# Performance work log

Measured on AMD Instinct MI355X. Metric: run time of the kernel, lower is better.

Reference implementation:

```python
import jax, jax.numpy as jnp
from jax import lax

D_MODEL = 1024
BATCH = 16
SEQ = 2048
DEPTH = 1

MEM_LEN = 256
EPS = 1e-6
NEG_INF = -1e30
CONV_WIDTH = 512
CONV_KERNEL = 31
NSA_HEADS = 8
HEAD_DIM = 64
NSA_WIDTH = NSA_HEADS * HEAD_DIM
NSA_KV_GROUPS = 2
HEADS_PER_GROUP = NSA_HEADS // NSA_KV_GROUPS
KV_WIDTH = NSA_KV_GROUPS * HEAD_DIM
MIX_WIDTH = CONV_WIDTH + NSA_WIDTH
ROT_DIM = HEAD_DIM // 4
ROPE_THETA = 500000.0
CMP_BLOCK = 32
CMP_STRIDE = 16
CMP_HIDDEN = 128
SEL_BLOCK = 64
N_SELECT = 16
N_LOCAL_SEL = 2
FORCED_SCORE = 1e9
WINDOW = 512
WIN_Q_BLOCK = 128
SEL_Q_CHUNK = 32
MEM_HEADS = 4
MEM_HEAD_DIM = D_MODEL // MEM_HEADS
PEER_HEADS = 8
PEER_KEYS = 128
PEER_EXPERTS = PEER_KEYS * PEER_KEYS
PEER_QDIM = 256
PEER_HALF = PEER_QDIM // 2
PEER_TOPK = 16
PEER_TOKEN_CHUNK = 128
IN_SIZES = [CONV_WIDTH, CONV_WIDTH, NSA_WIDTH,
            KV_WIDTH, KV_WIDTH, KV_WIDTH, KV_WIDTH, KV_WIDTH, KV_WIDTH,
            3 * NSA_HEADS]
IN_COLS = sum(IN_SIZES)
IN_SPLITS = [sum(IN_SIZES[:i + 1]) for i in range(len(IN_SIZES) - 1)]


def rmsnorm(x, g):
    xf = x.astype(jnp.float32)
    y = xf * lax.rsqrt(jnp.mean(xf * xf, axis=-1, keepdims=True) + EPS)
    return (y * g.astype(jnp.float32)).astype(x.dtype)


def layernorm(x, g, b):
    xf = x.astype(jnp.float32)
    mu = jnp.mean(xf, axis=-1, keepdims=True)
    var = jnp.mean(jnp.square(xf - mu), axis=-1, keepdims=True)
    y = (xf - mu) * lax.rsqrt(var + EPS) * g.astype(jnp.float32) + b.astype(jnp.float32)
    return y.astype(x.dtype)


def masked_softmax(s, mask):
    s = jnp.where(mask, s.astype(jnp.float32), NEG_INF)
    return jax.nn.softmax(s, axis=-1) * mask


def partial_rope(x, positions):
    half = ROT_DIM // 2
    inv = ROPE_THETA ** (-(jnp.arange(half, dtype=jnp.float32) * 2.0 / ROT_DIM))
    ang = positions.astype(jnp.float32)[..., None] * inv
    cos = jnp.cos(ang)[:, :, None, :]
    sin = jnp.sin(ang)[:, :, None, :]
    xr = x[..., :ROT_DIM].astype(jnp.float32)
    x1, x2 = xr[..., :half], xr[..., half:]
    rot = jnp.concatenate([x1 * cos - x2 * sin, x2 * cos + x1 * sin], axis=-1).astype(x.dtype)
    return jnp.concatenate([rot, x[..., ROT_DIM:]], axis=-1)


def conformer_conv(a, b, w_dw, b_dw, ln_g, ln_b):
    u = a * jax.nn.sigmoid(b)
    y = lax.conv_general_dilated(
        u, w_dw[:, None, :], window_strides=(1,), padding=[(CONV_KERNEL - 1, 0)],
        dimension_numbers=('NWC', 'WIO', 'NWC'), feature_group_count=CONV_WIDTH)
    y = layernorm(y + b_dw, ln_g, ln_b)
    return jax.nn.silu(y)


def compress_tokens(kv, pos_emb, w1, b1, w2, b2):
    B, T, G, dh = kv.shape
    n_cmp = (T - CMP_BLOCK) // CMP_STRIDE + 1
    idx = jnp.arange(n_cmp)[:, None] * CMP_STRIDE + jnp.arange(CMP_BLOCK)[None, :]
    blk = kv[:, idx] + pos_emb[:, None, :]
    blk = blk.transpose(0, 1, 3, 2, 4).reshape(B, n_cmp, G, CMP_BLOCK * dh)
    hdn = jax.nn.gelu(blk @ w1 + b1)
    return hdn @ w2 + b2


def nsa_mixer(q, k_c, v_c, k_s, v_s, k_w, v_w, gate_logits, positions,
              cmp_pos, cmp_w1, cmp_b1, cmp_w2, cmp_b2):
    B, T = q.shape[:2]
    G, Hg, dh = NSA_KV_GROUPS, HEADS_PER_GROUP, HEAD_DIM
    scale = dh ** -0.5
    t_idx = jnp.arange(T)
    kvr = lambda t: t.reshape(B, T, G, dh)
    k_c, v_c, k_s, v_s, k_w, v_w = map(kvr, (k_c, v_c, k_s, v_s, k_w, v_w))

    qg = q.reshape(B, T, G, Hg, dh)
    kc = compress_tokens(k_c, cmp_pos[0], cmp_w1[0], cmp_b1[0], cmp_w2[0], cmp_b2[0])
    vc = compress_tokens(v_c, cmp_pos[1], cmp_w1[1], cmp_b1[1], cmp_w2[1], cmp_b2[1])
    n_cmp = kc.shape[1]
    c_start = jnp.arange(n_cmp) * CMP_STRIDE
    s_c = jnp.einsum('btghd,bcgd->bghtc', qg, kc) * scale
    p_c = masked_softmax(s_c, (c_start + CMP_BLOCK - 1)[None, :] <= t_idx[:, None])
    o_cmp = jnp.einsum('bghtc,bcgd->btghd', p_c.astype(vc.dtype), vc)

    n_blk = T // SEL_BLOCK
    s_start = jnp.arange(n_blk) * SEL_BLOCK
    overlap = ((c_start[:, None] <= s_start[None, :] + SEL_BLOCK - 1)
               & (c_start[:, None] + CMP_BLOCK - 1 >= s_start[None, :])).astype(jnp.float32)
    imp = jnp.einsum('bghtc,cs->bgts', p_c, overlap)
    cur = t_idx // SEL_BLOCK
    blk = jnp.arange(n_blk)
    valid = blk[None, :] <= cur[:, None]
    dist = cur[:, None] - blk[None, :]
    forced = (blk[None, :] == 0) | ((dist >= 0) & (dist < N_LOCAL_SEL))
    imp = jnp.where(forced, FORCED_SCORE, jnp.where(valid, imp, -1.0))
    n_sel = min(N_SELECT, n_blk)
    _, sel_idx = lax.top_k(imp, n_sel)

    q_r = partial_rope(q.reshape(B, T, NSA_HEADS, dh), positions).reshape(B, T, G, Hg, dh)
    k_s = partial_rope(k_s, positions)
    k_w = partial_rope(k_w, positions)

    k_blocks = k_s.reshape(B, n_blk, SEL_BLOCK, G, dh).transpose(0, 3, 1, 2, 4)
    v_blocks = v_s.reshape(B, n_blk, SEL_BLOCK, G, dh).transpose(0, 3, 1, 2, 4)
    b_ix = jnp.arange(B)[:, None, None, None]
    g_ix = jnp.arange(G)[None, :, None, None]
    n_keys_sel = n_sel * SEL_BLOCK

    def sel_chunk(ci):
        s0 = ci * SEL_Q_CHUNK
        qc = lax.dynamic_slice_in_dim(q_r, s0, SEL_Q_CHUNK, axis=1)
        ic = lax.dynamic_slice_in_dim(sel_idx, s0, SEL_Q_CHUNK, axis=2)
        kg = k_blocks[b_ix, g_ix, ic].reshape(B, G, SEL_Q_CHUNK, n_keys_sel, dh)
        vg = v_blocks[b_ix, g_ix, ic].reshape(B, G, SEL_Q_CHUNK, n_keys_sel, dh)
        kpos = (ic[..., None] * SEL_BLOCK + jnp.arange(SEL_BLOCK)).reshape(B, G, SEL_Q_CHUNK, n_keys_sel)
        qpos = s0 + jnp.arange(SEL_Q_CHUNK)
        s = jnp.einsum('bqghd,bgqkd->bghqk', qc, kg) * scale
        p = masked_softmax(s, (kpos <= qpos[None, None, :, None])[:, :, None])
        return jnp.einsum('bghqk,bgqkd->bqghd', p.astype(vg.dtype), vg)

    o_slc = lax.map(sel_chunk, jnp.arange(T // SEL_Q_CHUNK))
    o_slc = jnp.moveaxis(o_slc, 0, 1).reshape(B, T, G, Hg, dh)

    k_pad = jnp.pad(k_w, ((0, 0), (WINDOW, 0), (0, 0), (0, 0)))
    v_pad = jnp.pad(v_w, ((0, 0), (WINDOW, 0), (0, 0), (0, 0)))
    band = WINDOW + WIN_Q_BLOCK

    def win_block(bi):
        s0 = bi * WIN_Q_BLOCK
        qb = lax.dynamic_slice_in_dim(q_r, s0, WIN_Q_BLOCK, axis=1)
        kb = lax.dynamic_slice_in_dim(k_pad, s0, band, axis=1)
        vb = lax.dynamic_slice_in_dim(v_pad, s0, band, axis=1)
        kpos = s0 - WINDOW + jnp.arange(band)
        qpos = s0 + jnp.arange(WIN_Q_BLOCK)
        mask = ((kpos[None, :] <= qpos[:, None]) & (kpos[None, :] > qpos[:, None] - WINDOW)
                & (kpos[None, :] >= 0))
        s = jnp.einsum('bqghd,bkgd->bghqk', qb, kb) * scale
        p = masked_softmax(s, mask)
        return jnp.einsum('bghqk,bkgd->bqghd', p.astype(vb.dtype), vb)

    o_win = lax.map(win_block, jnp.arange(T // WIN_Q_BLOCK))
    o_win = jnp.moveaxis(o_win, 0, 1).reshape(B, T, G, Hg, dh)

    g = jax.nn.sigmoid(gate_logits).reshape(B, T, G, Hg, 3)
    out = g[..., 0:1] * o_cmp + g[..., 1:2] * o_slc + g[..., 2:3] * o_win
    return out.reshape(B, T, NSA_WIDTH)


def memory_attention(hn, mem_n, w_q, w_k, w_v, w_o):
    B, T, D = hn.shape
    M = mem_n.shape[1]
    q = (hn @ w_q).reshape(B, T, MEM_HEADS, MEM_HEAD_DIM)
    k = (mem_n @ w_k).reshape(B, M, MEM_HEADS, MEM_HEAD_DIM)
    v = (mem_n @ w_v).reshape(B, M, MEM_HEADS, MEM_HEAD_DIM)
    s = jnp.einsum('bthd,bmhd->bhtm', q, k).astype(jnp.float32) * (MEM_HEAD_DIM ** -0.5)
    p = jax.nn.softmax(s, axis=-1).astype(v.dtype)
    o = jnp.einsum('bhtm,bmhd->bthd', p, v).reshape(B, T, D)
    return o @ w_o


def peer(hn, w_q, sub_keys, u_emb, v_emb):
    B, T, D = hn.shape
    q = (hn @ w_q).reshape(B, T, PEER_HEADS, 2, PEER_HALF)
    s = jnp.einsum('bthpd,hpkd->bthpk', q, sub_keys).astype(jnp.float32)
    s_top, i_top = lax.top_k(s, PEER_TOPK)
    cand = s_top[..., 0, :, None] + s_top[..., 1, None, :]
    cand_idx = i_top[..., 0, :, None] * PEER_KEYS + i_top[..., 1, None, :]
    n_cand = PEER_TOPK * PEER_TOPK
    best, pos = lax.top_k(cand.reshape(B, T, PEER_HEADS, n_cand), PEER_TOPK)
    experts = jnp.take_along_axis(cand_idx.reshape(B, T, PEER_HEADS, n_cand), pos, axis=-1)
    gates = jax.nn.softmax(best, axis=-1).astype(hn.dtype)
    n_tok = B * T
    n_ret = PEER_HEADS * PEER_TOPK
    xs = hn.reshape(n_tok // PEER_TOKEN_CHUNK, PEER_TOKEN_CHUNK, D)
    es = experts.reshape(n_tok // PEER_TOKEN_CHUNK, PEER_TOKEN_CHUNK, n_ret)
    gs = gates.reshape(n_tok // PEER_TOKEN_CHUNK, PEER_TOKEN_CHUNK, n_ret)

    def chunk(args):
        xc, ec, gc = args
        u = u_emb[ec]
        a = jax.nn.gelu(jnp.einsum('nd,nkd->nk', xc, u))
        return jnp.einsum('nk,nkd->nd', gc * a, v_emb[ec])

    y = lax.map(chunk, (xs, es, gs))
    return y.reshape(B, T, D)


def setup_inputs(seed: int = 0) -> dict:
    key = jax.random.key(seed)
    ks = jax.random.split(key, 32)
    L, D = DEPTH, D_MODEL
    nrm = lambda k, shape, sc: jax.random.normal(k, shape, jnp.float32) * sc
    gain = lambda k, shape: 1.0 + 0.02 * jax.random.normal(k, shape, jnp.float32)
    return {
        "x": nrm(ks[0], (BATCH, SEQ, D), 1.0),
        "mem": nrm(ks[1], (BATCH, MEM_LEN, D), 1.0),
        "positions": jnp.broadcast_to(jnp.arange(SEQ, dtype=jnp.int32), (BATCH, SEQ)),
        "mix_norm_g": gain(ks[2], (L, D)),
        "w_in": nrm(ks[3], (L, D, IN_COLS), D ** -0.5),
        "conv_dw_w": nrm(ks[4], (L, CONV_KERNEL, CONV_WIDTH), CONV_KERNEL ** -0.5),
        "conv_dw_b": nrm(ks[5], (L, CONV_WIDTH), 0.02),
        "conv_ln_g": gain(ks[6], (L, CONV_WIDTH)),
        "conv_ln_b": nrm(ks[7], (L, CONV_WIDTH), 0.02),
        "cmp_pos": nrm(ks[8], (L, 2, CMP_BLOCK, HEAD_DIM), 0.02),
        "cmp_w1": nrm(ks[9], (L, 2, CMP_BLOCK * HEAD_DIM, CMP_HIDDEN), (CMP_BLOCK * HEAD_DIM) ** -0.5),
        "cmp_b1": nrm(ks[10], (L, 2, CMP_HIDDEN), 0.02),
# ... rest of the reference not shown
```

## Files before the change

### kernel.hip

```cpp
#include <hip/hip_runtime.h>
#include <hip/hip_bf16.h>
#include <hip/hip_cooperative_groups.h>
#include <cstdio>
#include <cstdint>
namespace cg = cooperative_groups;

#ifndef COOP_MODE
#define COOP_MODE 1
#endif

typedef __attribute__((ext_vector_type(8))) short bf16x8;
typedef __attribute__((ext_vector_type(4))) short bf16x4;
typedef __attribute__((ext_vector_type(4))) float f32x4;
typedef unsigned short u16;

#define DEVI __device__ __forceinline__

constexpr int Bn = 16, T = 2048, D = 1024, NTOK = Bn * T, LDP = 2336;
constexpr int C_Q = 1024, C_KC = 1536, C_VC = 1664, C_KS = 1792, C_VS = 1920, C_KW = 2048, C_VW = 2176, C_GATE = 2304;
constexpr int SMEM_BYTES = 73728;
constexpr int LDA = 1088;
constexpr int LDHF = 1056;
constexpr int LDPQ = 2112;
constexpr int LDW1 = 2112;
// ... 533 lines not shown
        ps += pv;
        s[qt][kt][r] = pv;
      }
    l[qt] = l[qt] * alpha + ps;
#pragma unroll
    for (int dt = 0; dt < DH / 16; ++dt) o[qt][dt] *= alpha;
#pragma unroll
    for (int kk = 0; kk < 2; ++kk) {
      union { bf16x8 v; unsigned u[4]; } cv;
      cv.u[0] = pack2(s[qt][2 * kk][0], s[qt][2 * kk][1]);
      cv.u[1] = pack2(s[qt][2 * kk][2], s[qt][2 * kk][3]);
      cv.u[2] = pack2(s[qt][2 * kk + 1][0], s[qt][2 * kk + 1][1]);
      cv.u[3] = pack2(s[qt][2 * kk + 1][2], s[qt][2 * kk + 1][3]);
      pb[qt][kk] = cv.v;
    }
  }
#pragma unroll
  for (int dt = 0; dt < DH / 16; ++dt) {
#pragma unroll
    for (int kk = 0; kk < 2; ++kk) {
      union { bf16x8 v; uint2 h[2]; } cv;
      cv.h[0] = *(const uint2*)(sVt + (16 * dt + col) * LDV + 32 * kk + 4 * quad);
      cv.h[1] = *(const uint2*)(sVt + (16 * dt + col) * LDV + 32 * kk + 16 + 4 * quad);
#pragma unroll
      for (int qt = 0; qt < NQ; ++qt) o[qt][dt] = mfma16(cv.v, pb[qt][kk], o[qt][dt]);
    }
  }
}

DEVI void phase_nsa(const Params& p, unsigned char* smem) {
  u16* sK = (u16*)smem;
  u16* sVt = (u16*)(smem + 18432);
  float* impH = (float*)(smem + 35840);
  float* impT = (float*)(smem + 52736);
  unsigned* selm = (unsigned*)(smem + 56960);
  const float c2 = 0.125f * 1.4426950408889634f;
#pragma unroll 1
  for (int tile = blockIdx.x; tile < 2048; tile += gridDim.x) {
    const int tid = launder(threadIdx.x), lane = tid & 63, w = tid >> 6, col = lane & 15, quad = lane >> 4;
    const int qtile = 63 - (tile >> 5), bg = tile & 31, b = bg >> 1, g = bg & 1, q0 = qtile * 32;
    const int h = g * 4 + w;
    __syncthreads();
    if (tid < 32) selm[tid] = 0u;
    {
      const u16* kcp = p.kc + (size_t)bg * 128 * 64;
      const u16* vcp = p.vcT + (size_t)bg * 64 * 128;
#pragma unroll
      for (int i = 0; i < 4; ++i) {
        const int c = tid + 256 * i;
        const int row = c >> 3, ch = (c & 7) << 3;
        *(uint4*)(sK + row * 72 + ch) = *(const uint4*)(kcp + row * 64 + ch);
        const int row2 = c >> 4, ch2 = (c & 15) << 3;
        *(uint4*)(sVt + row2 * 136 + ch2) = *(const uint4*)(vcp + row2 * 128 + ch2);
      }
    }
    bf16x8 qf[2][2];
    float gate[2][3];
    int tq[2];
#pragma unroll
    for (int qt = 0; qt < 2; ++qt) {
      const int t = q0 + 16 * qt + col;
      tq[qt] = t;
      const size_t tok = (size_t)b * T + t;
      const u16* qp = p.proj + tok * LDP + C_Q + h * 64 + 8 * quad;
      qf[qt][0] = *(const bf16x8*)qp;
      qf[qt][1] = *(const bf16x8*)(qp + 32);
#pragma unroll
      for (int br = 0; br < 3; ++br) gate[qt][br] = sigmoidf_(bf2f(p.proj[tok * LDP + C_GATE + h * 3 + br]));
    }
    __syncthreads();

    f32x4 comb[2][4];
    {
      const int srcl = (lane + 48) & 63;
#pragma unroll
      for (int qt = 0; qt < 2; ++qt) {
        f32x4 s[8];
#pragma unroll
        for (int kt = 0; kt < 8; ++kt) {
          s[kt] = f32x4{0.f, 0.f, 0.f, 0.f};
#pragma unroll
          for (int ks = 0; ks < 2; ++ks) {
            const bf16x8 kf = *(const bf16x8*)(sK + (16 * kt + col) * 72 + 32 * ks + 8 * quad);
            s[kt] = mfma16(kf, qf[qt][ks], s[kt]);
          }
        }
        const int t = tq[qt];
        float mx = -1e30f;
#pragma unroll
        for (int kt = 0; kt < 8; ++kt)
#pragma unroll
          for (int r = 0; r < 4; ++r) {
            const int c = 16 * kt + 4 * quad + r;
            const bool v = (16 * c + 31) <= t;
            const float sv = v ? s[kt][r] : -1e30f;
            s[kt][r] = sv;
            mx = fmaxf(mx, sv);
          }
        mx = fmaxf(mx, __shfl_xor(mx, 16));
        mx = fmaxf(mx, __shfl_xor(mx, 32));
        float ps = 0.f;
#pragma unroll
        for (int kt = 0; kt < 8; ++kt)
#pragma unroll
          for (int r = 0; r < 4; ++r) {
            const float sv = s[kt][r];
            const float pv = (sv > -1e29f) ? fexp2((sv - mx) * c2) : 0.f;
            ps += pv;
            s[kt][r] = pv;
          }
        ps += __shfl_xor(ps, 16);
        ps += __shfl_xor(ps, 32);
        const float inv = ps > 0.f ? 1.f / ps : 0.f;
#pragma unroll
        for (int kt = 0; kt < 8; ++kt)
#pragma unroll
          for (int r = 0; r < 4; ++r) s[kt][r] *= inv;
        float prev3 = 0.f;
#pragma unroll
        for (int kt = 0; kt < 8; ++kt) {
          const float sum4 = s[kt][0] + s[kt][1] + s[kt][2] + s[kt][3];
          const float xs = __shfl(s[kt][3], srcl);
          const float extra = quad ? xs : prev3;
          prev3 = xs;
          impH[(w * 32 + 16 * qt + col) * 33 + 4 * kt + quad] = sum4 + extra;
        }
        bf16x8 pb[4];
#pragma unroll
        for (int kk = 0; kk < 4; ++kk) {
          union { bf16x8 v; unsigned u[4]; } cv;
          cv.u[0] = pack2(s[2 * kk][0], s[2 * kk][1]);
          cv.u[1] = pack2(s[2 * kk][2], s[2 * kk][3]);
          cv.u[2] = pack2(s[2 * kk + 1][0], s[2 * kk + 1][1]);
          cv.u[3] = pack2(s[2 * kk + 1][2], s[2 * kk + 1][3]);
          pb[kk] = cv.v;
        }
#pragma unroll
        for (int dt = 0; dt < 4; ++dt) {
          f32x4 oc = f32x4{0.f, 0.f, 0.f, 0.f};
#pragma unroll
          for (int kk = 0; kk < 4; ++kk) {
            union { bf16x8 v; uint2 hh[2]; } cv;
            cv.hh[0] = *(const uint2*)(sVt + (16 * dt + col) * 136 + 32 * kk + 4 * quad);
            cv.hh[1] = *(const uint2*)(sVt + (16 * dt + col) * 136 + 32 * kk + 16 + 4 * quad);
            oc = mfma16(cv.v, pb[kk], oc);
          }
          comb[qt][dt] = oc * gate[qt][0];
        }
      }
    }
#pragma unroll
    for (int qt = 0; qt < 2; ++qt) {
      const size_t tok = (size_t)b * T + tq[qt];
      union { bf16x8 v; unsigned u[4]; } own, par, res;
      own.v = qf[qt][0];
#pragma unroll
      for (int j = 0; j < 4; ++j) par.u[j] = (unsigned)__shfl_xor((int)own.u[j], 16);
      const float4 c0 = *(const float4*)(p.rope + tok * 16), c1 = *(const float4*)(p.rope + tok * 16 + 4);
      const float4 s0 = *(const float4*)(p.rope + tok * 16 + 8), s1 = *(const float4*)(p.rope + tok * 16 + 12);
      const float cs[8] = {c0.x, c0.y, c0.z, c0.w, c1.x, c1.y, c1.z, c1.w};
      const float sn[8] = {s0.x, s0.y, s0.z, s0.w, s1.x, s1.y, s1.z, s1.w};
#pragma unroll
      for (int j = 0; j < 4; ++j) {
        const float o0 = __uint_as_float(own.u[j] << 16), o1 = __uint_as_float(own.u[j] & 0xffff0000u);
        const float p0 = __uint_as_float(par.u[j] << 16), p1 = __uint_as_float(par.u[j] & 0xffff0000u);
        const float sg = (quad == 0) ? -1.f : 1.f;
        const float r0 = o0 * cs[2 * j] + sg * p0 * sn[2 * j];
        const float r1 = o1 * cs[2 * j + 1] + sg * p1 * sn[2 * j + 1];
        res.u[j] = (quad < 2) ? pack2(r0, r1) : own.u[j];
      }
      qf[qt][0] = res.v;
    }
    __syncthreads();
#pragma unroll
    for (int i = 0; i < 4; ++i) {
      const int cell = tid + 256 * i;
      const int qi = cell >> 5, s_ = cell & 31;
      const int cur = (q0 + qi) >> 6;
      float v = impH[(0 * 32 + qi) * 33 + s_] + impH[(1 * 32 + qi) * 33 + s_] + impH[(2 * 32 + qi) * 33 + s_] +
                impH[(3 * 32 + qi) * 33 + s_];
      const int dist = cur - s_;
      const bool forced = (s_ == 0) || (dist >= 0 && dist < 2);
      v = forced ? 1e9f : (s_ <= cur ? v : -1.f);
      impT[qi * 33 + s_] = v;
    }
    __syncthreads();
    {
      const int qi = tid >> 3, sub = tid & 7;
      unsigned bits = 0u;
#pragma unroll
      for (int k = 0; k < 4; ++k) {
        const int s_ = sub * 4 + k;
        const float v = impT[qi * 33 + s_];
        int rank = 0;
        for (int s2 = 0; s2 < 32; ++s2) {
          const float v2 = impT[qi * 33 + s2];
          rank += ((v2 > v) || (v2 == v && s2 < s_)) ? 1 : 0;
        }
        if (rank < 16) bits |= 1u << s_;
      }
      atomicOr(&selm[qi], bits);
    }
    __syncthreads();
    unsigned sm[2] = {selm[col], selm[16 + col]};
    unsigned uni = 0u;
#pragma unroll
    for (int i = 0; i < 32; ++i) uni |= selm[i];
    const int kbmax = (q0 + 31) >> 6;
    {
      float m[2] = {-1e30f, -1e30f}, l[2] = {0.f, 0.f};
      f32x4 o[2][4];
#pragma unroll
      for (int qt = 0; qt < 2; ++qt)
#pragma unroll
        for (int dt = 0; dt < 4; ++dt) o[qt][dt] = f32x4{0.f, 0.f, 0.f, 0.f};
      unsigned rem = (kbmax >= 31) ? uni : (uni & ((1u << (kbmax + 1)) - 1u));
      int kb = rem ? (__ffs((int)rem) - 1) : -1;
      uint4 rk0, rk1, rv0, rv1;
      const int lr0 = tid >> 3, lch = (tid & 7) << 3;
#define LOADKV_(kbx, CK, VT)                                                                                         \
      rk0 = *(const uint4*)(p.proj + ((size_t)b * T + (kbx) * 64 + lr0) * LDP + (CK) + g * 64 + lch);                 \
      rk1 = *(const uint4*)(p.proj + ((size_t)b * T + (kbx) * 64 + lr0 + 32) * LDP + (CK) + g * 64 + lch);            \
      rv0 = *(const uint4*)((VT) + ((size_t)bg * 64 + lr0) * LDT + (kbx) * 64 + lch);                                 \
      rv1 = *(const uint4*)((VT) + ((size_t)bg * 64 + lr0 + 32) * LDT + (kbx) * 64 + lch);
#define STOREKV_()                                                                                                   \
      *(uint4*)(sK + lr0 * 72 + lch) = rk0; *(uint4*)(sK + (lr0 + 32) * 72 + lch) = rk1;                              \
      *(uint4*)(sVt + lr0 * 72 + lch) = rv0; *(uint4*)(sVt + (lr0 + 32) * 72 + lch) = rv1;
      if (kb >= 0) { LOADKV_(kb, C_KS, p.vts) }
#pragma unroll 1
      while (kb >= 0) {
        rem &= rem - 1u;
        const int nkb = rem ? (__ffs((int)rem) - 1) : -1;
        __syncthreads();
        STOREKV_()
        if (nkb >= 0) { LOADKV_(nkb, C_KS, p.vts) }
        __syncthreads();
        attn_tile<64, 2, 72, 72>(sK, sVt, qf, o, m, l, c2, lane, [&](int qt, int kl) {
          const int kp = kb * 64 + kl;
          return (((sm[qt] >> kb) & 1u) != 0u) && (kp <= tq[qt]);
        });
        kb = nkb;
      }
#pragma unroll
      for (int qt = 0; qt < 2; ++qt) {
        float lt = l[qt];
        lt += __shfl_xor(lt, 16);
        lt += __shfl_xor(lt, 32);
        const float sc = lt > 0.f ? gate[qt][1] / lt : 0.f;
#pragma unroll
        for (int dt = 0; dt < 4; ++dt) comb[qt][dt] += o[qt][dt] * sc;
      }
    }
    {
      float m[2] = {-1e30f, -1e30f}, l[2] = {0.f, 0.f};
      f32x4 o[2][4];
#pragma unroll
      for (int qt = 0; qt < 2; ++qt)
#pragma unroll
        for (int dt = 0; dt < 4; ++dt) o[qt][dt] = f32x4{0.f, 0.f, 0.f, 0.f};
      const int kblo = (q0 >= 511) ? ((q0 - 511) >> 6) : 0;
      uint4 rk0, rk1, rv0, rv1;
      const int lr0 = tid >> 3, lch = (tid & 7) << 3;
      int kb = kblo;
      LOADKV_(kb, C_KW, p.vtw)
#pragma unroll 1
      while (kb >= 0) {
        const int nkb = (kb < kbmax) ? kb + 1 : -1;
        __syncthreads();
        STOREKV_()
        if (nkb >= 0) { LOADKV_(nkb, C_KW, p.vtw) }
        __syncthreads();
        attn_tile<64, 2, 72, 72>(sK, sVt, qf, o, m, l, c2, lane, [&](int qt, int kl) {
          const int kp = kb * 64 + kl;
          return (kp <= tq[qt]) && (kp > tq[qt] - 512);
        });
        kb = nkb;
      }
#undef LOADKV_
#undef STOREKV_
#pragma unroll
      for (int qt = 0; qt < 2; ++qt) {
        float lt = l[qt];
        lt += __shfl_xor(lt, 16);
        lt += __shfl_xor(lt, 32);
        const float sc = lt > 0.f ? gate[qt][2] / lt : 0.f;
#pragma unroll
        for (int dt = 0; dt < 4; ++dt) comb[qt][dt] += o[qt][dt] * sc;
      }
    }
#pragma unroll
    for (int qt = 0; qt < 2; ++qt) {
      const size_t tok = (size_t)b * T + tq[qt];
#pragma unroll
      for (int dt = 0; dt < 4; ++dt) {
        uint2 pk;
        pk.x = pack2(comb[qt][dt][0], comb[qt][dt][1]);
        pk.y = pack2(comb[qt][dt][2], comb[qt][dt][3]);
        *(uint2*)(p.mix + tok * LDA + 512 + h * 64 + 16 * dt + 4 * quad) = pk;
      }
    }
  }
}

DEVI void phase_resid(const Params& p, unsigned char* smem, const u16* A, const u16* Wt, const float* res, int ldres, float* ssq) {
  u16* sA = (u16*)smem; u16* sB = sA + 128 * 72;
  XCD_TILE_LOOP(idx, 256, 8) {
    GEMM_LANE_VARS
    const int mt = XCD_TILE_MT(idx, 8), nt_ = XCD_TILE_NT(idx, 8);
    const int m0 = mt * 128, n0 = nt_ * 128;
    f32x4 acc[4][4];
    gemm_mainloop<true>(tid, sA, sB, ARow{A, LDA}, Wt, LDA, m0, n0, 16, acc);
#pragma unroll
    for (int mi = 0; mi < 4; ++mi) {
      const int m = m0 + wm * 64 + 16 * mi + col;
      float ss = 0.f;
#pragma unroll
      for (int ni = 0; ni < 4; ++ni) {
        const int n = n0 + wn * 64 + 16 * ni + 4 * quad;
        const f32x4 v = acc[ni][mi];
        const float4 r = *(const float4*)(res + (size_t)m * ldres + n);
        float4 hv;
        hv.x = r.x + v[0]; hv.y = r.y + v[1]; hv.z = r.z + v[2]; hv.w = r.w + v[3];
        ss += hv.x * hv.x + hv.y * hv.y + hv.z * hv.z + hv.w * hv.w;
        *(float4*)(p.h + (size_t)m * LDHF + n) = hv;
        uint2 pk; pk.x = pack2(hv.x, hv.y); pk.y = pack2(hv.z, hv.w);
        *(uint2*)(p.hn + (size_t)m * LDA + n) = pk;
      }
      ss += __shfl_xor(ss, 16);
      ss += __shfl_xor(ss, 32);
      if (quad == 0) atomicAdd(ssq + m, ss);
    }
  }
}

DEVI void phase_scaled(const Params& p, unsigned char* smem, const u16* A, const u16* Wt, int ntn, const float* ssq, u16* outp, int ldo) {
  u16* sA = (u16*)smem; u16* sB = sA + 128 * 72;
  XCD_TILE_LOOP(idx, 256, ntn) {
    GEMM_LANE_VARS
    const int mt = XCD_TILE_MT(idx, ntn), nt_ = XCD_TILE_NT(idx, ntn);
    const int m0 = mt * 128, n0 = nt_ * 128;
    f32x4 acc[4][4];
    gemm_mainloop<true>(tid, sA, sB, ARow{A, LDA}, Wt, LDA, m0, n0, 16, acc);
#pragma unroll
    for (int mi = 0; mi < 4; ++mi) {
      const int m = m0 + wm * 64 + 16 * mi + col;
      const float rstd = rsqrtf(ssq[m] * (1.f / D) + 1e-6f);
#pragma unroll
      for (int ni = 0; ni < 4; ++ni) {
        const int n = n0 + wn * 64 + 16 * ni + 4 * quad;
        const f32x4 v = acc[ni][mi];
        uint2 pk; pk.x = pack2(v[0] * rstd, v[1] * rstd); pk.y = pack2(v[2] * rstd, v[3] * rstd);
        *(uint2*)(outp + (size_t)m * ldo + n) = pk;
      }
    }
  }
}

DEVI void phase_memattn(const Params& p, unsigned char* smem) {
  u16* sK = (u16*)smem;
  u16* sVt = (u16*)(smem + 33792);
  const float c2 = 0.0625f * 1.4426950408889634f;
#pragma unroll 1
  for (int tile = blockIdx.x; tile < 2048; tile += gridDim.x) {
    const int tid = launder(threadIdx.x), lane = tid & 63, w = tid >> 6, col = lane & 15, quad = lane >> 4;
    const int b = tile >> 7, head = (tile >> 5) & 3, q0 = (tile & 31) * 64;
    const size_t tok = (size_t)b * T + q0 + 16 * w + col;
    bf16x8 qf[1][8];
#pragma unroll
    for (int ks = 0; ks < 8; ++ks) qf[0][ks] = *(const bf16x8*)(p.qm + tok * LDA + head * 256 + 32 * ks + 8 * quad);
    float m[1] = {-1e30f}, l[1] = {0.f};
    f32x4 o[1][16];
#pragma unroll
    for (int dt = 0; dt < 16; ++dt) o[0][dt] = f32x4{0.f, 0.f, 0.f, 0.f};
#pragma unroll 1
    for (int kb = 0; kb < 4; ++kb) {
      __syncthreads();
#pragma unroll
      for (int i = 0; i < 8; ++i) {
        const int c = tid + 256 * i;
        const int row = c >> 5, ch = (c & 31) << 3;
        *(uint4*)(sK + row * 264 + ch) = *(const uint4*)(p.memk + ((size_t)b * 256 + kb * 64 + row) * LDA + head * 256 + ch);
      }
      __builtin_amdgcn_sched_barrier(0);
#pragma unroll
      for (int i = 0; i < 8; ++i) {
        const int c = tid + 256 * i;
        const int row2 = c >> 3, ch2 = (c & 7) << 3;
        *(uint4*)(sVt + row2 * 72 + ch2) = *(const uint4*)(p.memvt + ((size_t)(b * 4 + head) * 256 + row2) * 256 + kb * 64 + ch2);
      }
      __syncthreads();
      attn_tile<256, 1, 264, 72>(sK, sVt, qf, o, m, l, c2, lane, [&](int, int) { return true; });
    }
    float lt = l[0];
    lt += __shfl_xor(lt, 16);
    lt += __shfl_xor(lt, 32);
    const float inv = 1.f / lt;
#pragma unroll
    for (int dt = 0; dt < 16; ++dt) {
      uint2 pk;
      pk.x = pack2(o[0][dt][0] * inv, o[0][dt][1] * inv);
      pk.y = pack2(o[0][dt][2] * inv, o[0][dt][3] * inv);
      *(uint2*)(p.mix + tok * LDA + head * 256 + 16 * dt + 4 * quad) = pk;
    }
  }
}

__constant__ unsigned char kCandI[64] = {0,0,0,0,0,0,0,0,0,0,0,0,0,0,0,0, 1,1,1,1,1,1,1,1, 2,2,2,2,2, 3,3,3,3, 4,4,4, 5,5, 6,6, 7,7,
                                          8, 9, 10, 11, 12, 13, 14, 15, 0,0,0,0,0,0,0,0,0,0,0,0,0,0};
__constant__ unsigned char kCandJ[64] = {0,1,2,3,4,5,6,7,8,9,10,11,12,13,14,15, 0,1,2,3,4,5,6,7, 0,1,2,3,4, 0,1,2,3, 0,1,2, 0,1, 0,1, 0,1,
                                          0, 0, 0, 0, 0, 0, 0, 0, 0,0,0,0,0,0,0,0,0,0,0,0,0,0};

DEVI unsigned score_key(float v, int idx) {
  unsigned u = __float_as_uint(v);
  u = (u & 0x80000000u) ? ~u : (u | 0x80000000u);
  return (u & ~127u) | (unsigned)(127 - idx);
}
DEVI float key_score(unsigned k) {
  k &= ~127u;
  const unsigned u = (k & 0x80000000u) ? (k & 0x7fffffffu) : ~k;
  return __uint_as_float(u);
}

DEVI void phase_peer_route(const Params& p, unsigned char* smem) {
  u16* sA = (u16*)smem; u16* sB = sA + 128 * 72;
  unsigned* sScore = (unsigned*)smem;
  unsigned* sTop = (unsigned*)(smem + 36864);
  unsigned* sTmp = (unsigned*)(smem + 53248);
  {
    const int t0_ = launder(threadIdx.x);
    const int gw = (blockIdx.x * 256 + t0_) >> 6, nw = (gridDim.x * 256) >> 6;
    conv_fp8_rows(p.peer_u, p.ub8, p.uscale, 16384, gw, nw, t0_ & 63);
    conv_fp8_rows(p.peer_v, p.vb8, p.vscale, 16384, gw, nw, t0_ & 63);
  }
#pragma unroll 1
  for (int tile = blockIdx.x; tile < 256 * 8; tile += gridDim.x) {
    GEMM_LANE_VARS
    const int mt = tile >> 3, hd = tile & 7;
    const int m0 = mt * 128;
#pragma unroll 1
    for (int ph = 0; ph < 2; ++ph) {
      const int hp = hd * 2 + ph;
      f32x4 acc[4][4];
      __syncthreads();
      gemm_mainloop<false>(tid, sA, sB, ARow{p.pq + hp * 128, LDPQ}, p.subk + (size_t)hp * 128 * 128, 128, m0, 0, 2, acc);
#pragma unroll 1
      for (int hh = 0; hh < 2; ++hh) {
        if (wm == hh) {
#pragma unroll
          for (int mi = 0; mi < 4; ++mi) {
            const int row = 16 * mi + col;
#pragma unroll
            for (int ni = 0; ni < 4; ++ni) {
              const int n = wn * 64 + 16 * ni + 4 * quad;
              const f32x4 v = acc[ni][mi];
              uint4 kk;
              kk.x = score_key(v[0], n); kk.y = score_key(v[1], n + 1);
              kk.z = score_key(v[2], n + 2); kk.w = score_key(v[3], n + 3);
              *(uint4*)(sScore + row * 128 + n) = kk;
            }
          }
        }
        __syncthreads();
#pragma unroll 1
        for (int rg = 0; rg < 4; ++rg) {
          const int rbase = w * 16 + rg * 4;
          unsigned k0[4], k1[4], t0[4], t1[4], thr[4];
#pragma unroll
          for (int r = 0; r < 4; ++r) {
            k0[r] = sScore[(rbase + r) * 128 + lane];
            k1[r] = sScore[(rbase + r) * 128 + 64 + lane];
            t0[r] = ((k0[r] >> 16) << 7) | (k0[r] & 127u);
            t1[r] = ((k1[r] >> 16) << 7) | (k1[r] & 127u);
            thr[r] = 0u;
          }
#pragma unroll
          for (int bit = 22; bit >= 0; --bit) {
#pragma unroll
            for (int r = 0; r < 4; ++r) {
              const unsigned cand = thr[r] | (1u << bit);
              const int cnt = __popcll(__ballot(t0[r] >= cand)) + __popcll(__ballot(t1[r] >= cand));
              thr[r] = (cnt >= 16) ? cand : thr[r];
            }
          }
          unsigned* tmp = sTmp + w * 64;
#pragma unroll
          for (int r = 0; r < 4; ++r) {
            const unsigned long long b0 = __ballot(t0[r] >= thr[r]), b1 = __ballot(t1[r] >= thr[r]);
            const int pos0 = __builtin_amdgcn_mbcnt_hi((unsigned)(b0 >> 32), __builtin_amdgcn_mbcnt_lo((unsigned)b0, 0u));
            const int pos1 = __popcll(b0) + __builtin_amdgcn_mbcnt_hi((unsigned)(b1 >> 32), __builtin_amdgcn_mbcnt_lo((unsigned)b1, 0u));
            if (t0[r] >= thr[r]) tmp[r * 16 + pos0] = k0[r];
            if (t1[r] >= thr[r]) tmp[r * 16 + pos1] = k1[r];
          }
          __builtin_amdgcn_fence(__ATOMIC_RELEASE, "wavefront");
          __builtin_amdgcn_wave_barrier();
          __builtin_amdgcn_fence(__ATOMIC_ACQUIRE, "wavefront");
          {
            const int r = lane >> 4, ix = lane & 15;
            const unsigned mine = tmp[r * 16 + ix];
            const uint4 a = *(const uint4*)(tmp + r * 16), b = *(const uint4*)(tmp + r * 16 + 4), c = *(const uint4*)(tmp + r * 16 + 8),
                        d = *(const uint4*)(tmp + r * 16 + 12);
            const int rk = (a.x > mine) + (a.y > mine) + (a.z > mine) + (a.w > mine) + (b.x > mine) + (b.y > mine) + (b.z > mine) + (b.w > mine) +
                           (c.x > mine) + (c.y > mine) + (c.z > mine) + (c.w > mine) + (d.x > mine) + (d.y > mine) + (d.z > mine) + (d.w > mine);
            sTop[((hh * 64 + rbase + r) * 2 + ph) * 16 + rk] = mine;
          }
          __builtin_amdgcn_fence(__ATOMIC_RELEASE, "wavefront");
          __builtin_amdgcn_wave_barrier();
        }
        __syncthreads();
      }
    }
    const int ci = kCandI[lane], cj = kCandJ[lane];
    const bool act = lane < 50;
#pragma unroll 1
    for (int tg = 0; tg < 8; ++tg) {
      const int tb = w * 32 + tg * 4;
      unsigned k0[4], k1[4], ku[4], thr[4];
      float v[4];
#pragma unroll
      for (int r = 0; r < 4; ++r) {
        k0[r] = sTop[((tb + r) * 2 + 0) * 16 + ci];
        k1[r] = sTop[((tb + r) * 2 + 1) * 16 + cj];
        v[r] = key_score(k0[r]) + key_score(k1[r]);
        unsigned u = __float_as_uint(v[r]);
        u = (u & 0x80000000u) ? ~u : (u | 0x80000000u);
        ku[r] = act ? (((u >> 16) << 6) | (unsigned)(63 - lane)) : 0u;
        thr[r] = 0u;
      }
#pragma unroll
      for (int bit = 21; bit >= 0; --bit) {
#pragma unroll
        for (int r = 0; r < 4; ++r) {
          const unsigned cand = thr[r] | (1u << bit);
          const int cnt = __popcll(__ballot(ku[r] >= cand));
          thr[r] = (cnt >= 16) ? cand : thr[r];
        }
      }
#pragma unroll
      for (int r = 0; r < 4; ++r) {
        const bool sel = act && (ku[r] >= thr[r]);
        const unsigned long long ms = __ballot(sel);
        const int slot = __builtin_amdgcn_mbcnt_hi((unsigned)(ms >> 32), __builtin_amdgcn_mbcnt_lo((unsigned)ms, 0u));
        const float vmax = __int_as_float(__builtin_amdgcn_readlane(__float_as_int(v[r]), 0));
        const float e = sel ? __expf(v[r] - vmax) : 0.f;
        const float tot = wave_sum(e);
        if (sel) {
          const int eid = (127 - (int)(k0[r] & 127u)) * 128 + (127 - (int)(k1[r] & 127u));
          const size_t o = (size_t)(m0 + tb + r) * 128 + hd * 16 + slot;
          p.experts[o] = eid;
          p.gates[o] = e / tot;
        }
      }
    }
  }
}

DEVI void phase_peer_gather(const Params& p) {
  const int w0_ = threadIdx.x >> 6;
#pragma unroll 1
  for (int tok = blockIdx.x * 4 + w0_; tok < NTOK; tok += gridDim.x * 4) {
    const int tid = launder(threadIdx.x), lane = tid & 63;
    const float4* hp4 = (const float4*)(p.h + (size_t)tok * LDHF) + lane * 4;
    float hv[16], xn[16], y[16];
    {
      const float4 a0 = hp4[0], a1 = hp4[1], a2 = hp4[2], a3 = hp4[3];
      hv[0] = a0.x; hv[1] = a0.y; hv[2] = a0.z; hv[3] = a0.w; hv[4] = a1.x; hv[5] = a1.y; hv[6] = a1.z; hv[7] = a1.w;
      hv[8] = a2.x; hv[9] = a2.y; hv[10] = a2.z; hv[11] = a2.w; hv[12] = a3.x; hv[13] = a3.y; hv[14] = a3.z; hv[15] = a3.w;
    }
    float ss = 0.f;
#pragma unroll
    for (int i = 0; i < 16; ++i) ss += hv[i] * hv[i];
    ss = wave_sum(ss);
    const float rstd = rsqrtf(ss * (1.f / D) + 1e-6f);
    {
      const float4* g4 = (const float4*)p.peer_g + lane * 4;
      const float4 a0 = g4[0], a1 = g4[1], a2 = g4[2], a3 = g4[3];
      const float gg[16] = {a0.x, a0.y, a0.z, a0.w, a1.x, a1.y, a1.z, a1.w, a2.x, a2.y, a2.z, a2.w, a3.x, a3.y, a3.z, a3.w};
#pragma unroll
      for (int i = 0; i < 16; ++i) { xn[i] = hv[i] * rstd * gg[i]; y[i] = 0.f; }
    }
    const int e0 = p.experts[(size_t)tok * 128 + lane], e1 = p.experts[(size_t)tok * 128 + 64 + lane];
    const float g0 = p.gates[(size_t)tok * 128 + lane], g1 = p.gates[(size_t)tok * 128 + 64 + lane];
    const float su0 = p.uscale[e0], su1 = p.uscale[e1];
    const float sv0 = p.vscale[e0], sv1 = p.vscale[e1];
    float cf0 = 0.f, cf1 = 0.f, dsum = 0.f;
    uint4 ca[8], cb[8];
#define LOADB_(R, bi)                                                                                   \
    _Pragma("unroll") for (int u = 0; u < 8; ++u) {                                                       \
      const int kk_ = (((bi) & 7) << 3) + u;                                                             \
      const int e_ = __builtin_amdgcn_readlane((((bi) >> 3) & 1) ? e1 : e0, kk_);                        \
      R[u] = ((const uint4*)((((bi) >> 4) ? p.vb8 : p.ub8) + (size_t)e_ * 1024))[lane];                  \
    }
#define COMPU_(R, bi)                                                                                   \
    {                                                                                                    \
      float d8[8];                                                                                       \
      _Pragma("unroll") for (int u = 0; u < 8; ++u) {                                                     \
        const unsigned uu[4] = {R[u].x, R[u].y, R[u].z, R[u].w};                                         \
        f32x2 a2 = {0.f, 0.f};                                                                           \
        _Pragma("unroll") for (int j = 0; j < 4; ++j) {                                                   \
          const f32x2 lo = __builtin_amdgcn_cvt_pk_f32_fp8((int)uu[j], false);                           \
          const f32x2 hi = __builtin_amdgcn_cvt_pk_f32_fp8((int)uu[j], true);                            \
          a2 = xn2[2 * j] * lo + a2;                                                                     \
          a2 = xn2[2 * j + 1] * hi + a2;                                                                 \
        }                                                                                                \
        d8[u] = a2[0] + a2[1];                                                                           \
      }                                                                                                  \
          \
      float v4[4], v2[2];                                                                                \
      _Pragma("unroll") for (int i = 0; i < 4; ++i) {                                                     \
        const float snd = b5 ? d8[i] : d8[4 + i], kp = b5 ? d8[4 + i] : d8[i];                           \
        v4[i] = kp + __shfl_xor(snd, 32);                                                                \
      }                                                                                                  \
      _Pragma("unroll") for (int i = 0; i < 2; ++i) {                                                     \
        const float snd = b4 ? v4[i] : v4[2 + i], kp = b4 ? v4[2 + i] : v4[i];                           \
        v2[i] = kp + __shfl_xor(snd, 16);                                                                \
      }                                                                                                  \
      float v1;                                                                                          \
      { const float snd = b3 ? v2[0] : v2[1], kp = b3 ? v2[1] : v2[0]; v1 = kp + __shfl_xor(snd, 8); }   \
      v1 += __shfl_xor(v1, 4);                                                                           \
      v1 += __shfl_xor(v1, 2);                                                                           \
      v1 += __shfl_xor(v1, 1);                                                                           \
                \
      const float got = __shfl(v1, fsrc);                                                                \
      if ((lane >> 3) == ((bi) & 7)) dsum = got;                                                         \
    }                                                                                                    \
    if (((bi) & 7) == 7) {                                                                               \
      if (((bi) >> 3) & 1) cf1 = gelu_tanh(dsum * su1) * g1 * sv1; else cf0 = gelu_tanh(dsum * su0) * g0 * sv0; \
    }
#define COMPV_(R, bi)                                                                                   \
    _Pragma("unroll") for (int u = 0; u < 8; ++u) {                                                       \
      const int kk_ = (((bi) & 7) << 3) + u;                                                             \
      const float ck_ = __int_as_float(__builtin_amdgcn_readlane(__float_as_int((((bi) >> 3) & 1) ? cf1 : cf0), kk_)); \
      const f32x2 ck2 = {ck_, ck_};                                                                      \
      const unsigned uu[4] = {R[u].x, R[u].y, R[u].z, R[u].w};                                           \
      _Pragma("unroll") for (int j = 0; j < 4; ++j) {                                                     \
        const f32x2 lo = __builtin_amdgcn_cvt_pk_f32_fp8((int)uu[j], false);                             \
        const f32x2 hi = __builtin_amdgcn_cvt_pk_f32_fp8((int)uu[j], true);                              \
        y2[2 * j] = ck2 * lo + y2[2 * j];                                                                \
        y2[2 * j + 1] = ck2 * hi + y2[2 * j + 1];                                                        \
      }                                                                                                  \
    }
    const bool b5 = (lane & 32) != 0, b4 = (lane & 16) != 0, b3 = (lane & 8) != 0;
    const int fsrc = ((lane & 4) << 3) | ((lane & 2) << 3) | ((lane & 1) << 3);
    f32x2 xn2[8], y2[8];
#pragma unroll
    for (int i = 0; i < 8; ++i) { xn2[i] = f32x2{xn[2 * i], xn[2 * i + 1]}; y2[i] = f32x2{0.f, 0.f}; }
    LOADB_(ca, 0)
#pragma unroll 1
    for (int bi = 0; bi < 16; bi += 2) {
      LOADB_(cb, bi + 1)
      COMPU_(ca, bi)
      LOADB_(ca, bi + 2)
      COMPU_(cb, bi + 1)
    }
#pragma unroll 1
    for (int bi = 16; bi < 32; bi += 2) {
      LOADB_(cb, bi + 1)
      COMPV_(ca, bi)
      if (bi + 2 < 32) { LOADB_(ca, bi + 2) }
      COMPV_(cb, bi + 1)
    }
#undef LOADB_
#undef COMPU_
#undef COMPV_
#pragma unroll
    for (int i = 0; i < 8; ++i) { y[2 * i] = y2[i][0]; y[2 * i + 1] = y2[i][1]; }
    float s2 = 0.f;
    {
      const float4 a0 = hp4[0], a1 = hp4[1], a2 = hp4[2], a3 = hp4[3];
      const float hr[16] = {a0.x, a0.y, a0.z, a0.w, a1.x, a1.y, a1.z, a1.w, a2.x, a2.y, a2.z, a2.w, a3.x, a3.y, a3.z, a3.w};
#pragma unroll
      for (int i = 0; i < 16; ++i) { y[i] += hr[i]; s2 += y[i] * y[i]; }
    }
    s2 = wave_sum(s2);
    const float rs2 = rsqrtf(s2 * (1.f / D) + 1e-6f);
    {
      const float4* g4 = (const float4*)p.final_g + lane * 4;
      const float4 a0 = g4[0], a1 = g4[1], a2 = g4[2], a3 = g4[3];
      float4* o4 = (float4*)(p.out + (size_t)tok * D) + lane * 4;
      o4[0] = make_float4(y[0] * rs2 * a0.x, y[1] * rs2 * a0.y, y[2] * rs2 * a0.z, y[3] * rs2 * a0.w);
      o4[1] = make_float4(y[4] * rs2 * a1.x, y[5] * rs2 * a1.y, y[6] * rs2 * a1.z, y[7] * rs2 * a1.w);
      o4[2] = make_float4(y[8] * rs2 * a2.x, y[9] * rs2 * a2.y, y[10] * rs2 * a2.z, y[11] * rs2 * a2.w);
      o4[3] = make_float4(y[12] * rs2 * a3.x, y[13] * rs2 * a3.y, y[14] * rs2 * a3.z, y[15] * rs2 * a3.w);
    }
  }
}

#define XB_TMO      128
#define XB_XCNT(j)  (256  + 64 * (j))
#define XB_XSUB(j)  (1280 + 64 * (j))
#define XB_XGEN(j)  (2304 + 64 * (j))
#define XB_TOP      3328
#define XB_TOPGEN   3392
#define XCD_BAR_WORDS 3456
#define XB_SPIN_CAP (1u << 20)
#define LAS __attribute__((address_space(3)))
DEVI unsigned xb_ld(unsigned* q) { return __hip_atomic_load(q, __ATOMIC_RELAXED, __HIP_MEMORY_SCOPE_AGENT); }
DEVI unsigned xb_add(unsigned* q, unsigned v) { return __hip_atomic_fetch_add(q, v, __ATOMIC_RELAXED, __HIP_MEMORY_SCOPE_AGENT); }
DEVI unsigned xb_xcc_id() { return (unsigned)__builtin_amdgcn_s_getreg((3 << 11) | 20) & 0xFu; }
#define XB_SPIN(cond, bar) do { unsigned _sp = 0; while (cond) { __builtin_amdgcn_s_sleep(1); \
    if ((++_sp & 255u) == 0u) { if (xb_ld(&(bar)[XB_TMO])) break; if (_sp > XB_SPIN_CAP) { atomicAdd(&(bar)[XB_TMO], 1u); break; } } } } while (0)
struct XcdBarrier { unsigned* bar; unsigned x; volatile LAS unsigned* st; };
DEVI XcdBarrier xcd_barrier_post(unsigned* bar, volatile LAS unsigned* st) {
  XcdBarrier b; b.bar = bar; b.x = xb_xcc_id(); b.st = st;
  if (threadIdx.x == 0) (void)xb_add(&bar[XB_XCNT(b.x)], 1u);
  return b;
}
DEVI void xcd_barrier_complete(unsigned* bar, unsigned x, unsigned& nloc, unsigned& nx) {
  const unsigned G = gridDim.x * gridDim.y * gridDim.z;
  unsigned sum, cnt, mine, sp = 0u;
  for (;;) {
    sum = 0u; cnt = 0u; mine = 0u;
#pragma unroll
    for (unsigned j = 0; j < 16; ++j) { const unsigned c = xb_ld(&bar[XB_XCNT(j)]); sum += c; cnt += (c > 0u) ? 1u : 0u; mine = (j == x) ? c : mine; }
    if (sum == G) break;
    __builtin_amdgcn_s_sleep(1);
    if ((++sp & 255u) == 0u) { if (xb_ld(&bar[XB_TMO])) break; if (sp > XB_SPIN_CAP) { atomicAdd(&bar[XB_TMO], 1u); break; } }
  }
  nloc = mine > 0u ? mine : 1u; nx = cnt > 0u ? cnt : 1u;
}
DEVI void xcd_barrier(const XcdBarrier& b) {
  asm volatile("s_waitcnt vmcnt(0)" ::: "memory");
  __syncthreads();
  if (threadIdx.x == 0) {
    unsigned* bar = b.bar;
    __builtin_amdgcn_s_waitcnt(0);
    unsigned nloc = b.st[0], nx = b.st[1];
    if (nloc == 0u) { xcd_barrier_complete(bar, b.x, nloc, nx); b.st[0] = nloc; b.st[1] = nx; }
    const unsigned old = xb_add(&bar[XB_XSUB(b.x)], 1u);
    const unsigned gen = old / nloc;
    if (old + 1u == (gen + 1u) * nloc) {
      __builtin_amdgcn_fence(__ATOMIC_RELEASE, "agent");
      asm volatile("s_waitcnt vmcnt(0)" ::: "memory");
      const unsigned og = xb_add(&bar[XB_TOP], 1u);
      const unsigned tg = og / nx;
      if (og + 1u == (tg + 1u) * nx) xb_add(&bar[XB_TOPGEN], 1u);
      else XB_SPIN(xb_ld(&bar[XB_TOPGEN]) == tg, bar);
      __builtin_amdgcn_fence(__ATOMIC_ACQUIRE, "agent");
      xb_add(&bar[XB_XGEN(b.x)], 1u);
      asm volatile("s_waitcnt vmcnt(0)" ::: "memory");
    } else {
      XB_SPIN(xb_ld(&bar[XB_XGEN(b.x)]) == gen, bar);
      __builtin_amdgcn_fence(__ATOMIC_ACQUIRE, "agent");
      asm volatile("s_waitcnt vmcnt(0)" ::: "memory");
    }
  }
  __syncthreads();
}

template <bool COOP>
__global__ void __launch_bounds__(256, 2) mega(Params p, int ph_lo, int ph_hi) {
  __shared__ __attribute__((aligned(16))) unsigned char smem[SMEM_BYTES];
  __shared__ uint4 xb_words;
  if (threadIdx.x == 0) xb_words = make_uint4(0u, 0u, 0u, 0u);
  __syncthreads();
  XcdBarrier xb = xcd_barrier_post(p.bar, (volatile LAS unsigned*)&xb_words);
  (void)xb;
  if (COOP && ph_hi > 1000) cg::this_grid().sync();
#ifdef REPEAT_MASK
#define RUN_PHASE(i, call)                                                                   \
  if (ph_lo <= (i) && (i) <= ph_hi) {                                                        \
    call;                                                                                    \
    if (COOP && ((REPEAT_MASK >> (i)) & 1)) { cg::this_grid().sync(); call; }                \
    if (COOP && (i) < ph_hi) cg::this_grid().sync();                                         \
  }
#else
#define RUN_PHASE(i, call)                                                                   \
  if (ph_lo <= (i) && (i) <= ph_hi) {                                                        \
    call;                                                                                    \
    if (COOP && (i) < ph_hi) {                                                               \
      xcd_barrier(xb);                                                                       \
    }                                                                                        \
  }
#endif
  RUN_PHASE(0, phase0(p))
  RUN_PHASE(1, phase1(p, smem))
  RUN_PHASE(2, phase2(p, smem))
  RUN_PHASE(3, phase3(p, smem))
  RUN_PHASE(4, phase_nsa(p, smem))
  RUN_PHASE(5, phase_resid(p, smem, p.mix, p.woutT, p.x, D, p.ssq1))
  RUN_PHASE(6, phase_scaled(p, smem, p.hn, p.wmqT, 8, p.ssq1, p.qm, LDA))
  RUN_PHASE(7, phase_memattn(p, smem))
  RUN_PHASE(8, phase_resid(p, smem, p.mix, p.wmoT, p.h, LDHF, p.ssq2))
  RUN_PHASE(9, phase_scaled(p, smem, p.hn, p.wpqT, 16, p.ssq2, p.pq, LDPQ))
  RUN_PHASE(10, phase_peer_route(p, smem))
  RUN_PHASE(11, phase_peer_gather(p))
#undef RUN_PHASE
}

extern "C" void kernel_launch(void* const* d_in, const int* in_sizes, int n_in, void* d_out, int out_size, void* d_ws,
                              size_t ws_size, hipStream_t stream) {
  (void)in_sizes; (void)n_in; (void)out_size; (void)ws_size;
  Params p{};
  p.x = (const float*)d_in[0]; p.mem = (const float*)d_in[1]; p.pos = (const int*)d_in[2];
  p.mix_g = (const float*)d_in[3]; p.w_in = (const float*)d_in[4]; p.conv_w = (const float*)d_in[5];
  p.conv_b = (const float*)d_in[6]; p.ln_g = (const float*)d_in[7]; p.ln_b = (const float*)d_in[8];
  p.cmp_pos = (const float*)d_in[9]; p.cmp_w1 = (const float*)d_in[10]; p.cmp_b1 = (const float*)d_in[11];
  p.cmp_w2 = (const float*)d_in[12]; p.cmp_b2 = (const float*)d_in[13]; p.w_out = (const float*)d_in[14];
  p.memq_g = (const float*)d_in[15]; p.memkv_g = (const float*)d_in[16]; p.w_mq = (const float*)d_in[17];
  p.w_mk = (const float*)d_in[18]; p.w_mv = (const float*)d_in[19]; p.w_mo = (const float*)d_in[20];
  p.peer_g = (const float*)d_in[21]; p.peer_wq = (const float*)d_in[22]; p.peer_sk = (const float*)d_in[23];
  p.peer_u = (const float*)d_in[24]; p.peer_v = (const float*)d_in[25]; p.final_g = (const float*)d_in[26];
  p.out = (float*)d_out;
  unsigned char* ws = (unsigned char*)d_ws;
  size_t off = 0;
  auto take = [&](size_t bytes) { unsigned char* r = ws + off; off += (bytes + 255) & ~(size_t)255; return r; };
  unsigned char* regA = take((size_t)NTOK * LDA * 2);
  unsigned char* regB = take((size_t)NTOK * LDP * 2);
  unsigned char* regC = take((size_t)NTOK * LDA * 2);
  p.hn = (u16*)regA; p.ub8 = regA; p.vb8 = regA + (size_t)16384 * 1024;
  p.uscale = (float*)(regA + (size_t)2 * 16384 * 1024); p.vscale = p.uscale + 16384;
  p.proj = (u16*)regB; p.qm = (u16*)regB; p.pq = (u16*)regB;
  p.mix = (u16*)regC; p.experts = (int*)regC; p.gates = (float*)(regC + (size_t)NTOK * 128 * 4);
  p.h = (float*)take((size_t)NTOK * LDHF * 4);
  p.vts = (u16*)take((size_t)Bn * 2 * 64 * LDT * 2);
  p.vtw = (u16*)take((size_t)Bn * 2 * 64 * LDT * 2);
  p.memn = (u16*)take((size_t)Bn * 256 * LDA * 2);
  p.memk = (u16*)take((size_t)Bn * 256 * LDA * 2);
  p.memvt = (u16*)take((size_t)Bn * 256 * D * 2);
  p.winT = (u16*)take((size_t)2432 * LDA * 2);
  p.woutT = (u16*)take((size_t)1024 * LDA * 2);
  p.wmqT = (u16*)take((size_t)1024 * LDA * 2);
  p.wmkT = (u16*)take((size_t)1024 * LDA * 2);
  p.wmvT = (u16*)take((size_t)1024 * LDA * 2);
  p.wmoT = (u16*)take((size_t)1024 * LDA * 2);
  p.wpqT = (u16*)take((size_t)2048 * LDA * 2);
  p.subk = (u16*)take((size_t)16 * 128 * 128 * 2);
  p.w1T = (u16*)take((size_t)2 * 128 * LDW1 * 2);
  p.w2T = (u16*)take((size_t)2 * 128 * 128 * 2);
  p.biasp = (float*)take(256 * 4);
  p.rope = (float*)take((size_t)NTOK * 16 * 4);
  p.hdn = (u16*)take((size_t)2 * 4096 * 128 * 2);
  p.kc = (u16*)take((size_t)Bn * 2 * 128 * 64 * 2);
  p.vcT = (u16*)take((size_t)Bn * 2 * 64 * 128 * 2);
  p.ssq1 = (float*)take((size_t)NTOK * 4);
  p.ssq2 = (float*)take((size_t)NTOK * 4);
  p.bar = (unsigned*)take(16384);
  if (off > ws_size) { fprintf(stderr, "workspace too small: need %zu have %zu\n", off, ws_size); return; }

#if COOP_MODE
  static int grid_blocks = 0;
  if (!grid_blocks) {
    int dev = 0, cus = 0, per_cu = 0;
    hipGetDevice(&dev);
    hipDeviceGetAttribute(&cus, hipDeviceAttributeMultiprocessorCount, dev);
    hipOccupancyMaxActiveBlocksPerMultiprocessor(&per_cu, mega<true>, 256, 0);
    if (per_cu > 2) per_cu = 2;
    if (per_cu < 1) per_cu = 1;
    grid_blocks = cus * per_cu;
  }
  int lo = 0, hi = NPHASE;
  void* args[] = {&p, &lo, &hi};
  (void)hipMemsetAsync(p.bar, 0, 16384, stream);
  hipError_t e = hipLaunchCooperativeKernel((void*)mega<true>, dim3(grid_blocks), dim3(256), args, 0, stream);
  if (e != hipSuccess) fprintf(stderr, "cooperative launch failed: %s (grid %d)\n", hipGetErrorString(e), grid_blocks);
#else
  for (int ph = 0; ph <= NPHASE; ++ph) mega<false><<<dim3(512), dim3(256), 0, stream>>>(p, ph, ph);
#endif
}
```

Before: 3.227 ms.

## Drop fp32 residual stream buffer and carry residual in bf16

Removes the fp32 residual copy h: both residual phases now write only the bf16 hn buffer. The second residual phase and the PEER gather read the residual back from bf16 hn. The PEER expert tables are moved into regC so they no longer alias hn. This cuts roughly 128 MB of fp32 writes and several fp32 reads of the residual stream, at the cost of rounding the residual to bf16 between sub-layers, which loses precision in the final output.

```diff
diff --git a/kernel.hip b/kernel.hip
--- a/kernel.hip
+++ b/kernel.hip
@@ -859,7 +859,8 @@
   }
 }
 
-DEVI void phase_resid(const Params& p, unsigned char* smem, const u16* A, const u16* Wt, const float* res, int ldres, float* ssq) {
+template <bool RESB>
+DEVI void phase_resid(const Params& p, unsigned char* smem, const u16* A, const u16* Wt, const float* res, float* ssq) {
   u16* sA = (u16*)smem; u16* sB = sA + 128 * 72;
   XCD_TILE_LOOP(idx, 256, 8) {
     GEMM_LANE_VARS
@@ -875,11 +876,17 @@
       for (int ni = 0; ni < 4; ++ni) {
         const int n = n0 + wn * 64 + 16 * ni + 4 * quad;
         const f32x4 v = acc[ni][mi];
-        const float4 r = *(const float4*)(res + (size_t)m * ldres + n);
+        float4 r;
+        if (RESB) {
+          const uint2 rb = *(const uint2*)(p.hn + (size_t)m * LDA + n);
+          r.x = __uint_as_float(rb.x << 16); r.y = __uint_as_float(rb.x & 0xffff0000u);
+          r.z = __uint_as_float(rb.y << 16); r.w = __uint_as_float(rb.y & 0xffff0000u);
+        } else {
+          r = *(const float4*)(res + (size_t)m * D + n);
+        }
         float4 hv;
         hv.x = r.x + v[0]; hv.y = r.y + v[1]; hv.z = r.z + v[2]; hv.w = r.w + v[3];
         ss += hv.x * hv.x + hv.y * hv.y + hv.z * hv.z + hv.w * hv.w;
-        *(float4*)(p.h + (size_t)m * LDHF + n) = hv;
         uint2 pk; pk.x = pack2(hv.x, hv.y); pk.y = pack2(hv.z, hv.w);
         *(uint2*)(p.hn + (size_t)m * LDA + n) = pk;
       }
@@ -1116,12 +1123,13 @@
 #pragma unroll 1
   for (int tok = blockIdx.x * 4 + w0_; tok < NTOK; tok += gridDim.x * 4) {
     const int tid = launder(threadIdx.x), lane = tid & 63;
-    const float4* hp4 = (const float4*)(p.h + (size_t)tok * LDHF) + lane * 4;
+    const uint4* hp4 = (const uint4*)(p.hn + (size_t)tok * LDA + lane * 16);
     float hv[16], xn[16], y[16];
     {
-      const float4 a0 = hp4[0], a1 = hp4[1], a2 = hp4[2], a3 = hp4[3];
-      hv[0] = a0.x; hv[1] = a0.y; hv[2] = a0.z; hv[3] = a0.w; hv[4] = a1.x; hv[5] = a1.y; hv[6] = a1.z; hv[7] = a1.w;
-      hv[8] = a2.x; hv[9] = a2.y; hv[10] = a2.z; hv[11] = a2.w; hv[12] = a3.x; hv[13] = a3.y; hv[14] = a3.z; hv[15] = a3.w;
+      const uint4 a0 = hp4[0], a1 = hp4[1];
+      const unsigned hu[8] = {a0.x, a0.y, a0.z, a0.w, a1.x, a1.y, a1.z, a1.w};
+#pragma unroll
+      for (int i = 0; i < 8; ++i) { hv[2 * i] = __uint_as_float(hu[i] << 16); hv[2 * i + 1] = __uint_as_float(hu[i] & 0xffff0000u); }
     }
     float ss = 0.f;
 #pragma unroll
@@ -1223,10 +1231,14 @@
     for (int i = 0; i < 8; ++i) { y[2 * i] = y2[i][0]; y[2 * i + 1] = y2[i][1]; }
     float s2 = 0.f;
     {
-      const float4 a0 = hp4[0], a1 = hp4[1], a2 = hp4[2], a3 = hp4[3];
-      const float hr[16] = {a0.x, a0.y, a0.z, a0.w, a1.x, a1.y, a1.z, a1.w, a2.x, a2.y, a2.z, a2.w, a3.x, a3.y, a3.z, a3.w};
-#pragma unroll
-      for (int i = 0; i < 16; ++i) { y[i] += hr[i]; s2 += y[i] * y[i]; }
+      const uint4 a0 = hp4[0], a1 = hp4[1];
+      const unsigned hu[8] = {a0.x, a0.y, a0.z, a0.w, a1.x, a1.y, a1.z, a1.w};
+#pragma unroll
+      for (int i = 0; i < 8; ++i) {
+        y[2 * i] += __uint_as_float(hu[i] << 16);
+        y[2 * i + 1] += __uint_as_float(hu[i] & 0xffff0000u);
+        s2 += y[2 * i] * y[2 * i] + y[2 * i + 1] * y[2 * i + 1];
+      }
     }
     s2 = wave_sum(s2);
     const float rs2 = rsqrtf(s2 * (1.f / D) + 1e-6f);
@@ -1334,10 +1346,10 @@
   RUN_PHASE(2, phase2(p, smem))
   RUN_PHASE(3, phase3(p, smem))
   RUN_PHASE(4, phase_nsa(p, smem))
-  RUN_PHASE(5, phase_resid(p, smem, p.mix, p.woutT, p.x, D, p.ssq1))
+  RUN_PHASE(5, phase_resid<false>(p, smem, p.mix, p.woutT, p.x, p.ssq1))
   RUN_PHASE(6, phase_scaled(p, smem, p.hn, p.wmqT, 8, p.ssq1, p.qm, LDA))
   RUN_PHASE(7, phase_memattn(p, smem))
-  RUN_PHASE(8, phase_resid(p, smem, p.mix, p.wmoT, p.h, LDHF, p.ssq2))
+  RUN_PHASE(8, phase_resid<true>(p, smem, p.mix, p.wmoT, nullptr, p.ssq2))
   RUN_PHASE(9, phase_scaled(p, smem, p.hn, p.wpqT, 16, p.ssq2, p.pq, LDPQ))
   RUN_PHASE(10, phase_peer_route(p, smem))
   RUN_PHASE(11, phase_peer_gather(p))
@@ -1364,11 +1376,15 @@
   unsigned char* regA = take((size_t)NTOK * LDA * 2);
   unsigned char* regB = take((size_t)NTOK * LDP * 2);
   unsigned char* regC = take((size_t)NTOK * LDA * 2);
-  p.hn = (u16*)regA; p.ub8 = regA; p.vb8 = regA + (size_t)16384 * 1024;
-  p.uscale = (float*)(regA + (size_t)2 * 16384 * 1024); p.vscale = p.uscale + 16384;
+  p.hn = (u16*)regA;
   p.proj = (u16*)regB; p.qm = (u16*)regB; p.pq = (u16*)regB;
   p.mix = (u16*)regC; p.experts = (int*)regC; p.gates = (float*)(regC + (size_t)NTOK * 128 * 4);
-  p.h = (float*)take((size_t)NTOK * LDHF * 4);
+  {
+    unsigned char* tb = regC + (size_t)2 * NTOK * 128 * 4;
+    p.ub8 = tb; p.vb8 = tb + (size_t)16384 * 1024;
+    p.uscale = (float*)(tb + (size_t)2 * 16384 * 1024); p.vscale = p.uscale + 16384;
+  }
+  p.h = nullptr;
   p.vts = (u16*)take((size_t)Bn * 2 * 64 * LDT * 2);
   p.vtw = (u16*)take((size_t)Bn * 2 * 64 * LDT * 2);
   p.memn = (u16*)take((size_t)Bn * 256 * LDA * 2);
```

New measurement: 3.060 ms. -5.2%, faster.
